# Kernel optimization log

Measured on AMD Instinct MI355X. Metric: run time of the kernel, lower is better.

Reference implementation:

```python
"""Hybrid YOCO-style decoder trunk: HGRN2 self-decoder layers followed by sliding-window GQA (with attention sinks) cross-decoder layers that all read ONE shared K/V, every layer also cross-attending into a fixed memory.

Inputs:
  x          (BATCH, SEQ, D_MODEL) float32   residual stream
  mem        (BATCH, MEM_TOKENS, D_MODEL)     memory tokens
  positions  (BATCH, SEQ) int32               absolute positions (rotary)
  plus per-layer parameters (see setup_inputs).
Output:
  (BATCH, SEQ, D_MODEL) residual stream after DEPTH layers.

Layer l (sandwich norm): h <- h + RMSNorm_post(W_out [branch_main * silu(g_main) ; branch_mem * silu(g_mem)]),
where all branch inputs come from one combined projection of RMSNorm_pre(h).
"""
import jax, jax.numpy as jnp
from jax import lax
import numpy as np

D_MODEL = 1024
BATCH = 8
SEQ = 2048
DEPTH = 4

N_A_LAYERS = DEPTH // 2
N_B_LAYERS = DEPTH - N_A_LAYERS

HG_HEADS = 8
HG_DK = 128
HG_DV = D_MODEL // HG_HEADS
HG_KEY_WIDTH = HG_HEADS * HG_DK
HG_VAL_WIDTH = HG_HEADS * HG_DV
HG_CHUNK = 64

SWA_Q_HEADS = 16
SWA_KV_HEADS = 4
SWA_GROUP = SWA_Q_HEADS // SWA_KV_HEADS
SWA_HEAD_DIM = 64
SWA_WIDTH = SWA_Q_HEADS * SWA_HEAD_DIM
SWA_KV_WIDTH = SWA_KV_HEADS * SWA_HEAD_DIM
WINDOW = 128
SWA_BLOCK = WINDOW

MEM_TOKENS = 256
MEM_HEADS = 4
MEM_HEAD_DIM = 128
MEM_WIDTH = MEM_HEADS * MEM_HEAD_DIM

ROPE_THETA = 10000.0
NORM_EPS = 1e-6

A_IN_SPLITS = (HG_KEY_WIDTH, HG_KEY_WIDTH, HG_VAL_WIDTH, HG_VAL_WIDTH, MEM_WIDTH, MEM_WIDTH)
B_IN_SPLITS = (SWA_WIDTH, SWA_WIDTH, MEM_WIDTH, MEM_WIDTH)
A_IN_WIDTH = sum(A_IN_SPLITS)
B_IN_WIDTH = sum(B_IN_SPLITS)
A_OUT_WIDTH = HG_VAL_WIDTH + MEM_WIDTH
B_OUT_WIDTH = SWA_WIDTH + MEM_WIDTH


def rms_norm(x, g):
    xf = x.astype(jnp.float32)
    y = xf * lax.rsqrt(jnp.mean(xf * xf, axis=-1, keepdims=True) + NORM_EPS)
    return (y * g.astype(jnp.float32)).astype(x.dtype)


def split_cols(z, sizes):
    return jnp.split(z, list(np.cumsum(sizes)[:-1]), axis=-1)


def rope_tables(positions, dim):
    inv_freq = ROPE_THETA ** (-jnp.arange(0, dim, 2, dtype=jnp.float32) / dim)
    ang = positions.astype(jnp.float32)[..., None] * inv_freq
    return jnp.cos(ang), jnp.sin(ang)


def apply_rope(x, cos, sin):
    xf = x.astype(jnp.float32)
    x1, x2 = jnp.split(xf, 2, axis=-1)
    c = cos[:, :, None, :]
    s = sin[:, :, None, :]
    return jnp.concatenate([x1 * c - x2 * s, x2 * c + x1 * s], axis=-1).astype(x.dtype)


def memory_attention(mq, mem_n, w_mem_kv):
    b, s, _ = mq.shape
    q = mq.reshape(b, s, MEM_HEADS, MEM_HEAD_DIM)
    kv = jnp.einsum('bmd,de->bme', mem_n, w_mem_kv)
    k, v = jnp.split(kv, 2, axis=-1)
    k = k.reshape(b, -1, MEM_HEADS, MEM_HEAD_DIM)
    v = v.reshape(b, -1, MEM_HEADS, MEM_HEAD_DIM)
    scores = jnp.einsum('bshd,bmhd->bhsm', q, k).astype(jnp.float32) * (MEM_HEAD_DIM ** -0.5)
    p = jax.nn.softmax(scores, axis=-1)
    o = jnp.einsum('bhsm,bmhd->bshd', p.astype(v.dtype), v)
    return o.reshape(b, s, MEM_WIDTH)


def hgrn2_mixer(q_pre, f_pre, i_in, lb, out_norm_g):
    """HGRN2: f = lb + (1-lb) sigmoid(f_pre); S_t = diag(f_t) S_{t-1} + (1-f_t) i_t^T; o_t = S_t^T silu(q_t).
    Chunkwise: exact intra-chunk pairwise decays, inter-chunk state carried by lax.scan.
    q_pre,f_pre [B,S,HG_KEY_WIDTH]; i_in [B,S,HG_VAL_WIDTH]; lb [HG_KEY_WIDTH] in (0,1)."""
    b, s, _ = q_pre.shape
    n_chunks = s // HG_CHUNK
    lbf = lb.astype(jnp.float32).reshape(HG_HEADS, HG_DK)
    fp = f_pre.astype(jnp.float32).reshape(b, s, HG_HEADS, HG_DK)
    log_f = jnp.logaddexp(jnp.log(lbf), jnp.log1p(-lbf) + jax.nn.log_sigmoid(fp))
    k = (1.0 - lbf) * jax.nn.sigmoid(-fp)
    q = jax.nn.silu(q_pre.astype(jnp.float32)).reshape(b, s, HG_HEADS, HG_DK)
    v = i_in.astype(jnp.float32).reshape(b, s, HG_HEADS, HG_DV)

    def to_chunks(t):
        return t.reshape(b, n_chunks, HG_CHUNK, HG_HEADS, -1).transpose(1, 0, 3, 2, 4)

    causal = jnp.tril(jnp.ones((HG_CHUNK, HG_CHUNK), dtype=bool))

    def step(state, xs):
        qc, kc, vc, lfc = xs
        cum = jnp.cumsum(lfc, axis=2)
        inter = jnp.einsum('bhtk,bhkv->bhtv', qc * jnp.exp(cum), state)
        diff = cum[:, :, :, None, :] - cum[:, :, None, :, :]
        decay = jnp.exp(jnp.where(causal[:, :, None], diff, -jnp.inf))
        scores = jnp.einsum('bhtsk,bhsk->bhts', qc[:, :, :, None, :] * decay, kc)
        intra = jnp.einsum('bhts,bhsv->bhtv', scores, vc)
        last = cum[:, :, -1, :]
        k_dec = kc * jnp.exp(last[:, :, None, :] - cum)
        state = jnp.exp(last)[..., None] * state + jnp.einsum('bhsk,bhsv->bhkv', k_dec, vc)
        return state, inter + intra

    state0 = jnp.zeros((b, HG_HEADS, HG_DK, HG_DV), jnp.float32)
    _, o = lax.scan(step, state0, (to_chunks(q), to_chunks(k), to_chunks(v), to_chunks(log_f)))
    o = o.transpose(1, 0, 3, 2, 4).reshape(b, s, HG_HEADS, HG_DV)
    o = o * lax.rsqrt(jnp.mean(o * o, axis=-1, keepdims=True) + NORM_EPS)
    o = o * out_norm_g.astype(jnp.float32).reshape(HG_HEADS, HG_DV)
    return o.reshape(b, s, HG_VAL_WIDTH).astype(q_pre.dtype)


def sliding_window_sink_attention(q, k, v, sinks):
    """Causal window-WINDOW GQA with per-head sink logits, in banded 128-blocks.
    q [B,S,HQ,dh] (roped); k,v [B,S,HKV,dh] (k roped); sinks [HQ]."""
    b, s = q.shape[:2]
    nb = s // SWA_BLOCK
    qb = q.reshape(b, nb, SWA_BLOCK, SWA_KV_HEADS, SWA_GROUP, SWA_HEAD_DIM)
    kb = k.reshape(b, nb, SWA_BLOCK, SWA_KV_HEADS, SWA_HEAD_DIM)
    vb = v.reshape(b, nb, SWA_BLOCK, SWA_KV_HEADS, SWA_HEAD_DIM)
    pad_k = jnp.zeros_like(kb[:, :1])
    pad_v = jnp.zeros_like(vb[:, :1])
    k2 = jnp.concatenate([jnp.concatenate([pad_k, kb[:, :-1]], axis=1), kb], axis=2)
    v2 = jnp.concatenate([jnp.concatenate([pad_v, vb[:, :-1]], axis=1), vb], axis=2)
    scores = jnp.einsum('bnqhgd,bnkhd->bnhgqk', qb, k2).astype(jnp.float32) * (SWA_HEAD_DIM ** -0.5)
    blk = jnp.arange(nb)[:, None, None]
    qpos = blk * SWA_BLOCK + jnp.arange(SWA_BLOCK)[None, :, None]
    kpos = (blk - 1) * SWA_BLOCK + jnp.arange(2 * SWA_BLOCK)[None, None, :]
    dist = qpos - kpos
    mask = (dist >= 0) & (dist < WINDOW) & (kpos >= 0)
    scores = jnp.where(mask[None, :, None, None], scores, -jnp.inf)
    sink = sinks.astype(jnp.float32).reshape(SWA_KV_HEADS, SWA_GROUP)[None, None, :, :, None, None]
    m = jnp.maximum(jnp.max(scores, axis=-1, keepdims=True), sink)
    p = jnp.exp(scores - m)
    p = p / (jnp.sum(p, axis=-1, keepdims=True) + jnp.exp(sink - m))
    o = jnp.einsum('bnhgqk,bnkhd->bnqhgd', p.astype(v2.dtype), v2)
    return o.reshape(b, s, SWA_WIDTH)


def shared_kv(h, kv_norm_g, w_kv_shared, cos, sin):
    b, s, _ = h.shape
    kv = jnp.einsum('bsd,de->bse', rms_norm(h, kv_norm_g), w_kv_shared)
    k, v = jnp.split(kv, 2, axis=-1)
    k = apply_rope(k.reshape(b, s, SWA_KV_HEADS, SWA_HEAD_DIM), cos, sin)
    v = v.reshape(b, s, SWA_KV_HEADS, SWA_HEAD_DIM)
    return k, v


def setup_inputs(seed: int = 0) -> dict:
    key = jax.random.key(seed)
    ks = jax.random.split(key, 20)

    def nrm(k, shape, scale):
        return jax.random.normal(k, shape, jnp.float32) * scale

    x = nrm(ks[0], (BATCH, SEQ, D_MODEL), 1.0)
    mem = nrm(ks[1], (BATCH, MEM_TOKENS, D_MODEL), 1.0)
    offsets = jax.random.randint(ks[2], (BATCH, 1), 0, 4096, dtype=jnp.int32)
    positions = offsets + jnp.arange(SEQ, dtype=jnp.int32)[None, :]
    return {
        "x": x,
        "mem": mem,
        "positions": positions,
        "pre_norm_g": 1.0 + nrm(ks[3], (DEPTH, D_MODEL), 0.02),
        "post_norm_g": 1.0 + nrm(ks[4], (DEPTH, D_MODEL), 0.02),
        "mem_norm_g": 1.0 + nrm(ks[5], (DEPTH, D_MODEL), 0.02),
        "w_mem_kv": nrm(ks[6], (DEPTH, D_MODEL, 2 * MEM_WIDTH), D_MODEL ** -0.5),
        "a_w_in": nrm(ks[7], (N_A_LAYERS, D_MODEL, A_IN_WIDTH), D_MODEL ** -0.5),
        "a_lb_logits": nrm(ks[8], (N_A_LAYERS + 1, HG_KEY_WIDTH), 0.5),
        "a_out_norm_g": 1.0 + nrm(ks[9], (N_A_LAYERS, HG_VAL_WIDTH), 0.02),
        "a_w_out": nrm(ks[10], (N_A_LAYERS, A_OUT_WIDTH, D_MODEL), A_OUT_WIDTH ** -0.5),
        "kv_norm_g": 1.0 + nrm(ks[11], (D_MODEL,), 0.02),
        "w_kv_shared": nrm(ks[12], (D_MODEL, 2 * SWA_KV_WIDTH), D_MODEL ** -0.5),
        "b_w_in": nrm(ks[13], (N_B_LAYERS, D_MODEL, B_IN_WIDTH), D_MODEL ** -0.5),
        "b_sinks": nrm(ks[14], (N_B_LAYERS, SWA_Q_HEADS), 0.5),
        "b_w_out": nrm(ks[15], (N_B_LAYERS, B_OUT_WIDTH, D_MODEL), B_OUT_WIDTH ** -0.5),
    }


def reference(x, mem, positions, pre_norm_g, post_norm_g, mem_norm_g, w_mem_kv,
              a_w_in, a_lb_logits, a_out_norm_g, a_w_out,
              kv_norm_g, w_kv_shared, b_w_in, b_sinks, b_w_out):
    b, s, _ = x.shape
    cos, sin = rope_tables(positions, SWA_HEAD_DIM)
    lb_all = jnp.cumsum(jax.nn.softmax(a_lb_logits.astype(jnp.float32), axis=0), axis=0)
    h = x
    k_sh = None
    v_sh = None
    for layer in range(DEPTH):
        xn = rms_norm(h, pre_norm_g[layer])
        mem_n = rms_norm(mem, mem_norm_g[layer])
        if layer < N_A_LAYERS:
            z = jnp.einsum('bsd,de->bse', xn, a_w_in[layer])
            q_pre, f_pre, i_in, g_main, mq, g_mem = split_cols(z, A_IN_SPLITS)
            o_main = hgrn2_mixer(q_pre, f_pre, i_in, lb_all[layer], a_out_norm_g[layer])
            o_main = o_main * jax.nn.silu(g_main)
            o_mem = memory_attention(mq, mem_n, w_mem_kv[layer]) * jax.nn.silu(g_mem)
            y = jnp.einsum('bse,ed->bsd', jnp.concatenate([o_main, o_mem], axis=-1), a_w_out[layer])
        else:
            if layer == N_A_LAYERS:
                k_sh, v_sh = shared_kv(h, kv_norm_g, w_kv_shared, cos, sin)
            j = layer - N_A_LAYERS
            z = jnp.einsum('bsd,de->bse', xn, b_w_in[j])
            q, g_main, mq, g_mem = split_cols(z, B_IN_SPLITS)
            q = apply_rope(q.reshape(b, s, SWA_Q_HEADS, SWA_HEAD_DIM), cos, sin)
            o_main = sliding_window_sink_attention(q, k_sh, v_sh, b_sinks[j]) * jax.nn.silu(g_main)
            o_mem = memory_attention(mq, mem_n, w_mem_kv[layer]) * jax.nn.silu(g_mem)
            y = jnp.einsum('bse,ed->bsd', jnp.concatenate([o_main, o_mem], axis=-1), b_w_out[j])
        h = h + rms_norm(y, post_norm_g[layer])
    return h
```

## Files before the change

### kernel.hip

```cpp
#include <hip/hip_runtime.h>
#include <hip/hip_cooperative_groups.h>
#include <cstdio>
#include <cstdint>
namespace cg = cooperative_groups;
namespace pg8 {
#define PG8_LAS __attribute__((address_space(3)))
typedef unsigned short bf16_t;
typedef short bf16x8 __attribute__((ext_vector_type(8)));
typedef float f32x4 __attribute__((ext_vector_type(4)));
typedef unsigned u32x4 __attribute__((ext_vector_type(4)));
constexpr int BM = 256, BK = 64, HALF = 128, HTB = HALF * BK * 2  , STAGE_BYTES = 8 * HTB, NXCD = 8, WGM = 8;

__host__ __device__ __forceinline__ int lds_byte(int r, int c) { const int st = (r >> 4) * 2 + (c >> 5), rr = r & 15, cc = c & 31, ob = rr * 64 + cc * 2; return st * 1024 + (ob ^ (((ob >> 9) & 1) << 5)); }
__host__ __device__ __forceinline__ void stage_rc(int b, int& R, int& C) { const int st = b / 1024, sb = b % 1024, swz = sb ^ (((sb >> 9) & 1) << 5); R = (st >> 1) * 16 + swz / 64; C = (st & 1) * 32 + (swz % 64) / 2; }
__host__ __device__ __forceinline__ int perm32(int rho) { const int n = rho >> 4, i = rho & 15; return 8 * (i >> 2) + 4 * n + (i & 3); }

struct Unit { int pm, pn; };
struct Gemm { const bf16_t* A; const bf16_t* Bt; int M, N, K, lda; };

struct StaticOrder {
    int nM, nN, nwg, G, c;
    __host__ __device__ void init(int M, int N, int G_, int c_) { nM = M / BM; nN = N / BM; nwg = nM * nN; G = G_; c = c_; }
    __host__ __device__ bool next(int i, Unit& u) const {
        const long L = (long)i * G + c; if (L >= nwg) return false;
// ... 88 lines not shown
            PG8_LDB(B0, 1, 0); PG8_SCHED; PG8_LDA(At, 1, 0); PG8_STAGE(PG8_SA(0, 1), a2 + hstepA, offA);
            PG8_WAIT_L(8); PG8_BAR; PG8_WAIT_L(0); PG8_MMA(0, 0, At, B0); PG8_BAR; PG8_SCHED;
            PG8_LDB(B1, 1, 1); PG8_STAGE(PG8_SB(1, 0), b3, offB);
            PG8_BAR; PG8_WAIT_L(0); PG8_MMA(0, 1, At, B1); PG8_BAR;
            PG8_LDA(At, 1, 1); PG8_STAGE(PG8_SA(1, 0), a3, offA);
            PG8_BAR; PG8_WAIT_L(0); PG8_MMA(1, 0, At, B0); PG8_BAR; PG8_SCHED;
            PG8_STAGE(PG8_SB(1, 1), b3 + hstepB, offB);
            PG8_WAIT_V(6); PG8_BAR; PG8_MMA(1, 1, At, B1); PG8_BAR;
            }
        }
        if constexpr (ALIGN_EPI) { if (wr == 0) PG8_BAR; }
        if constexpr (!Epi::AFTER_DRAIN) { E(acc, cur, wr, wc, fr, fq); S.done(cur); }
        if (!has_next) break;
#pragma unroll
        for (int a = 0; a < 2; ++a)
#pragma unroll
            for (int b = 0; b < 2; ++b)
#pragma unroll
                for (int m = 0; m < 4; ++m)
#pragma unroll
                    for (int n = 0; n < 2; ++n) acc[a][b][m][n] = (f32x4){0.f, 0.f, 0.f, 0.f};
        cur = nxt; cA = nA; cB = nB; ++ui;
        if constexpr (ALIGN_EPI) { if (wr == 1) PG8_BAR; }
    }
    PG8_WAIT_V(0);
    if constexpr (!ALIGN_EPI) { if (wr == 0) PG8_BAR; }
    PG8_BAR;
    if constexpr (Epi::AFTER_DRAIN) { E.fused(acc, cur, wr, wc, fr, fq, lds, wid, lane); S.done(cur); }
#undef PG8_SA
#undef PG8_SB
#undef PG8_STAGE
#undef PG8_LDA
#undef PG8_LDB
#undef PG8_MMA
#undef PG8_WAIT_V
#undef PG8_WAIT_L
#undef PG8_BAR
#undef PG8_SCHED
}
}

#define LAS __attribute__((address_space(3)))
typedef unsigned short bf16_t;
typedef short bf16x8 __attribute__((ext_vector_type(8)));
typedef float f32x4 __attribute__((ext_vector_type(4)));
typedef unsigned u32x4 __attribute__((ext_vector_type(4)));
typedef unsigned u32x2 __attribute__((ext_vector_type(2)));

constexpr int NTOK = 16384, DM = 1024, SEQ = 2048;
constexpr int A_IN = 5120, B_IN = 3072, OUT_K = 1536;
constexpr float EPS = 1e-6f;
constexpr float LOG2E = 1.4426950408889634f;
constexpr size_t MiB = 1u << 20;
constexpr size_t WS_WA_IN = 1 * MiB, WS_WA_OUT = 21 * MiB, WS_MKV = 27 * MiB, WS_XN = 43 * MiB, WS_Z = 75 * MiB, WS_END = 235 * MiB;
constexpr size_t ZT_WMEM = 0, ZT_MEMHAT = 8 * MiB;
constexpr size_t ZB_WIN0 = 96 * MiB, ZB_WIN1 = 103 * MiB, ZB_WOUT = 109 * MiB, ZB_COS = 115 * MiB, ZB_SIN = 117 * MiB, ZB_KV = 119 * MiB;
constexpr int LDS_BYTES = 147456;

#define XB_TMO      128
#define XB_XCNT(j)  (256  + 64 * (j))
#define XB_XSUB(j)  (1280 + 64 * (j))
#define XB_XGEN(j)  (2304 + 64 * (j))
#define XB_TOP      3328
#define XB_TOPGEN   3392
#define XCD_BAR_WORDS 3456
#define XB_SPIN_CAP (1u << 18)

__device__ __forceinline__ unsigned xb_ld(unsigned* p)              { return __hip_atomic_load(p, __ATOMIC_RELAXED, __HIP_MEMORY_SCOPE_AGENT); }
__device__ __forceinline__ unsigned xb_add(unsigned* p, unsigned v) { return __hip_atomic_fetch_add(p, v, __ATOMIC_RELAXED, __HIP_MEMORY_SCOPE_AGENT); }
__device__ __forceinline__ unsigned xb_xcc_id() { return (unsigned)__builtin_amdgcn_s_getreg((3 << 11) | 20) & 0xFu; }
#define XB_SPIN(cond, bar) do { unsigned _sp = 0; while (cond) { __builtin_amdgcn_s_sleep(1); \
    if ((++_sp & 255u) == 0u) { if (xb_ld(&(bar)[XB_TMO])) break; if (_sp > XB_SPIN_CAP) { atomicAdd(&(bar)[XB_TMO], 1u); break; } } } } while (0)

struct XcdBarrier {
    unsigned* bar; unsigned x;
    volatile LAS unsigned* st;
};

__device__ __forceinline__ XcdBarrier xcd_barrier_post(unsigned* bar, volatile LAS unsigned* st) {
    XcdBarrier b; b.bar = bar; b.x = xb_xcc_id(); b.st = st;
    if (threadIdx.x == 0) (void)xb_add(&bar[XB_XCNT(b.x)], 1u);
    return b;
}
__device__ __forceinline__ void xcd_barrier_complete(unsigned* bar, unsigned x, unsigned& nloc, unsigned& nx) {
    const unsigned G = gridDim.x * gridDim.y * gridDim.z;
    unsigned sum, cnt, mine, sp = 0u;
    for (;;) {
        sum = 0u; cnt = 0u; mine = 0u;
#pragma unroll
        for (unsigned j = 0; j < 16; ++j) { const unsigned c = xb_ld(&bar[XB_XCNT(j)]); sum += c; cnt += (c > 0u) ? 1u : 0u; mine = (j == x) ? c : mine; }
        if (sum == G) break;
        __builtin_amdgcn_s_sleep(1);
        if ((++sp & 255u) == 0u) { if (xb_ld(&bar[XB_TMO])) break; if (sp > XB_SPIN_CAP) { atomicAdd(&bar[XB_TMO], 1u); break; } }
    }
    nloc = mine > 0u ? mine : 1u; nx = cnt > 0u ? cnt : 1u;
}

__device__ __forceinline__ void xcd_barrier(const XcdBarrier& b) {
    asm volatile("s_waitcnt vmcnt(0)" ::: "memory");
    __syncthreads();
    if (threadIdx.x == 0) {
        unsigned* bar = b.bar;
        __builtin_amdgcn_s_waitcnt(0);
        unsigned nloc = b.st[0], nx = b.st[1];
        if (nloc == 0u) { xcd_barrier_complete(bar, b.x, nloc, nx); b.st[0] = nloc; b.st[1] = nx; }
        const unsigned old = xb_add(&bar[XB_XSUB(b.x)], 1u);
        const unsigned gen = old / nloc;
// ... 174 lines not shown
__device__ __forceinline__ void vt_scatter(LAS unsigned char* vt_base, int vstr, u32x4 v) {
    LAS unsigned short* p = (LAS unsigned short*)vt_base; const int s = vstr >> 1;
    p[0 * s] = (unsigned short)(v.x & 0xffffu); p[1 * s] = (unsigned short)(v.x >> 16); p[2 * s] = (unsigned short)(v.y & 0xffffu); p[3 * s] = (unsigned short)(v.y >> 16);
    p[4 * s] = (unsigned short)(v.z & 0xffffu); p[5 * s] = (unsigned short)(v.z >> 16); p[6 * s] = (unsigned short)(v.w & 0xffffu); p[7 * s] = (unsigned short)(v.w >> 16);
}
__device__ __forceinline__ void mem_unit(LAS unsigned char* lds, int u, int l, const bf16_t* MKV, bf16_t* Z, int ldz, int qcol, int gcol, int tid, bool dry) {
    constexpr int D = 128, NK = 256, KSTR = (D + 8) * 2, VSTR = (NK + 8) * 2;
    LAS unsigned char* Kl = lds; LAS unsigned char* VT = lds + NK * KSTR;
    const int tile = u >> 2, hm = u & 3, b = tile >> 3;
    const bf16_t* kv = MKV + (size_t)(b * 256) * 4096 + l * 1024 + hm * 128;
#pragma unroll 4
    for (int i = 0; i < 8; ++i) {
        const int p = tid + 512 * i, key = p >> 4, c8 = p & 15;
        const u32x4 kq = *(const u32x4*)(kv + (size_t)key * 4096 + c8 * 8);
        const u32x4 vq = *(const u32x4*)(kv + (size_t)key * 4096 + 512 + c8 * 8);
        *(LAS u32x4*)(Kl + key * KSTR + c8 * 16) = kq;
        vt_scatter(VT + (c8 * 8) * VSTR + key * 2, VSTR, vq);
    }
    __syncthreads();
    const int w = tid >> 6, lane = tid & 63, c = lane & 15, g = lane >> 4;
    const float sc2 = 0.08838834764831845f * LOG2E;
#pragma unroll 1
    for (int rt = 0; rt < 2; ++rt) {
        const int tok = tile * 256 + w * 32 + rt * 16 + c;
        bf16_t* row = Z + (size_t)tok * ldz;
        attn_rowtile2<D, NK, false>(Kl, VT, row + qcol + hm * 128, row + gcol + hm * 128, row + qcol + hm * 128, sc2, 0.f, 0, false, c, g, dry);
    }
    __syncthreads();
}
__device__ __forceinline__ void swa_unit(LAS unsigned char* lds, int u, const bf16_t* KV, bf16_t* Z, const float* sinks, int tid, bool dry) {
    constexpr int D = 64, NK = 256, KSTR = (D + 8) * 2, VSTR = (NK + 8) * 2;
    LAS unsigned char* Kl = lds; LAS unsigned char* VT = lds + NK * KSTR;
    const int nb = u & 15, kvh = (u >> 4) & 3, b = u >> 6;
#pragma unroll
    for (int i = 0; i < 4; ++i) {
        const int p = tid + 512 * i, key = p >> 3, c8 = p & 7, pos = (nb - 1) * 128 + key;
        u32x4 kq = {0u, 0u, 0u, 0u}, vq = {0u, 0u, 0u, 0u};
        if (pos >= 0) { const bf16_t* src = KV + (size_t)(b * SEQ + pos) * 512 + kvh * 64 + c8 * 8; kq = *(const u32x4*)src; vq = *(const u32x4*)(src + 256); }
        *(LAS u32x4*)(Kl + key * KSTR + c8 * 16) = kq;
        vt_scatter(VT + (c8 * 8) * VSTR + key * 2, VSTR, vq);
    }
    __syncthreads();
    const int w = tid >> 6, lane = tid & 63, c = lane & 15, g = lane >> 4;
    const int hq = kvh * 4 + (w >> 1);
    const float sink2 = sinks[hq] * LOG2E;
#pragma unroll 1
    for (int rt = 0; rt < 4; ++rt) {
        const int i = (w & 1) * 64 + rt * 16 + c;
        bf16_t* row = Z + (size_t)(b * SEQ + nb * 128 + i) * B_IN;
        attn_rowtile2<D, NK, true>(Kl, VT, row + hq * 64, row + 1024 + hq * 64, row + 1024 + hq * 64, 0.125f * LOG2E, sink2, i, nb == 0, c, g, dry);
    }
    __syncthreads();
}
__device__ __forceinline__ void hgrn_unit(LAS unsigned char* lds, bf16_t* Zb, int h, int layer, const float* lblog, const float* gnorm, int tid, bool dry) {
    constexpr int L_RAWQ = 0, L_RAWF = 16384, L_OBUF = 0, L_RAWG = 32768, L_VT = 49152, L_QH = 67584, L_QT = 84992, L_KT = 102400, L_KHT = 119808, L_P15 = 144384;
    constexpr int VTS = 144, QS = 272;
    const int lane = tid & 63, w = tid >> 6, c = lane & 15, g = lane >> 4;
    const int kc = tid & 127, blk = tid >> 7;
    float lbv;
    { const int chn = h * 128 + kc; const float a0 = lblog[chn], a1 = lblog[1024 + chn], a2 = lblog[2048 + chn]; const float mx = fmaxf(a0, fmaxf(a1, a2));
      const float e0 = expf(a0 - mx), e1 = expf(a1 - mx), e2 = expf(a2 - mx); lbv = (layer == 0 ? e0 : e0 + e1) / (e0 + e1 + e2); }
    const float oml = 1.0f - lbv;
    const int t4 = tid >> 3, vs = (tid & 7) * 16;
    f32x4 gn[4];
#pragma unroll
    for (int i = 0; i < 4; ++i) gn[i] = *(const f32x4*)(gnorm + vs + 4 * i);
    f32x4 S[8];
#pragma unroll
    for (int i = 0; i < 8; ++i) S[i] = (f32x4){0.f, 0.f, 0.f, 0.f};
    u32x4 rq[2], rf[2], rv[2], rg[2];
    const bf16_t* zh = Zb + h * 128;
#pragma unroll
    for (int i = 0; i < 2; ++i) { const int p = tid + 512 * i, row = p >> 4, c8 = p & 15; const bf16_t* src = zh + (size_t)row * A_IN + c8 * 8;
        rq[i] = *(const u32x4*)src; rf[i] = *(const u32x4*)(src + 1024); rv[i] = *(const u32x4*)(src + 2048); rg[i] = *(const u32x4*)(src + 3072); }
#pragma unroll 1
    for (int ch = 0; ch < 32; ++ch) {
#pragma unroll
        for (int i = 0; i < 2; ++i) { const int p = tid + 512 * i, row = p >> 4, c8 = p & 15;
            *(LAS u32x4*)(lds + L_RAWQ + row * 256 + c8 * 16) = rq[i]; *(LAS u32x4*)(lds + L_RAWF + row * 256 + c8 * 16) = rf[i]; *(LAS u32x4*)(lds + L_RAWG + row * 256 + c8 * 16) = rg[i];
            vt_scatter(lds + L_VT + (c8 * 8) * VTS + row * 2, VTS, rv[i]); }
        if (ch + 1 < 32) {
#pragma unroll
            for (int i = 0; i < 2; ++i) { const int p = tid + 512 * i, row = p >> 4, c8 = p & 15; const bf16_t* src = zh + (size_t)((ch + 1) * 64 + row) * A_IN + c8 * 8;
                rq[i] = *(const u32x4*)src; rf[i] = *(const u32x4*)(src + 1024); rv[i] = *(const u32x4*)(src + 2048); rg[i] = *(const u32x4*)(src + 3072); }
        }
        __syncthreads();
        {
            float P[16], kk[16], qs[16]; float run = 1.0f;
            const LAS unsigned short* rF = (const LAS unsigned short*)(lds + L_RAWF) + (16 * blk) * 128 + kc;
            const LAS unsigned short* rQ = (const LAS unsigned short*)(lds + L_RAWQ) + (16 * blk) * 128 + kc;
#pragma unroll
            for (int s = 0; s < 16; ++s) {
                float fp = bf2f(rF[s * 128]); const float qp = bf2f(rQ[s * 128]);
                fp = fminf(fmaxf(fp, -30.f), 30.f);
                const float e = fast_exp2(-fp * LOG2E), sg = fast_rcp(1.0f + e);
                const float f = lbv + oml * sg; run *= f; P[s] = fmaxf(run, 1e-30f); kk[s] = oml * (e * sg);
                qs[s] = silu_f(qp);
            }
            const float P7 = P[7], P15 = P[15], iP7 = fast_rcp(P7), r157 = P15 * iP7;
            LAS unsigned short* qh = (LAS unsigned short*)(lds + L_QH) + (16 * blk) * (QS / 2) + kc;
            LAS unsigned short* qt = (LAS unsigned short*)(lds + L_QT) + (16 * blk) * (QS / 2) + kc;
            LAS unsigned short* kt = (LAS unsigned short*)(lds + L_KT) + (16 * blk) * (QS / 2) + kc;
            float khv[16];
#pragma unroll
            for (int s = 0; s < 16; ++s) {
                const float qhv = qs[s] * P[s], qtv = qhv * iP7, ktv = kk[s] * P7 * fast_rcp(P[s]);
                khv[s] = ktv * r157;
                qh[s * (QS / 2)] = (unsigned short)pk2(qhv, qhv); qt[s * (QS / 2)] = (unsigned short)pk2(qtv, qtv); kt[s * (QS / 2)] = (unsigned short)pk2(ktv, ktv);
            }
            u32x4 k0, k1; k0.x = pk2(khv[0], khv[1]); k0.y = pk2(khv[2], khv[3]); k0.z = pk2(khv[4], khv[5]); k0.w = pk2(khv[6], khv[7]);
            k1.x = pk2(khv[8], khv[9]); k1.y = pk2(khv[10], khv[11]); k1.z = pk2(khv[12], khv[13]); k1.w = pk2(khv[14], khv[15]);
            *(LAS u32x4*)(lds + L_KHT + (blk * 128 + kc) * 48) = k0; *(LAS u32x4*)(lds + L_KHT + (blk * 128 + kc) * 48 + 16) = k1;
            *(LAS float*)(lds + L_P15 + (blk * 128 + kc) * 4) = P15;
        }
        __syncthreads();
#pragma unroll 1
        for (int b2 = 0; b2 < 4; ++b2) {
            const int tb = 16 * b2;
            f32x4 aS = {0.f, 0.f, 0.f, 0.f};
#pragma unroll
            for (int k4 = 0; k4 < 4; ++k4) {
                const bf16x8 a = *(const LAS bf16x8*)(lds + L_KT + (tb + c) * QS + k4 * 64 + g * 16);
                const bf16x8 b = *(const LAS bf16x8*)(lds + L_QT + (tb + c) * QS + k4 * 64 + g * 16);
                aS = mfma16(a, b, aS);
            }
#pragma unroll
            for (int r = 0; r < 4; ++r) if (4 * g + r > c) aS[r] = 0.f;
            u32x4 pw; pw.x = pk2(aS[0], aS[1]); pw.y = pk2(aS[2], aS[3]); pw.z = 0u; pw.w = 0u;
            const u32x2 vv = *(const LAS u32x2*)(lds + L_VT + (16 * w + c) * VTS + (tb + 4 * g) * 2);
            u32x4 vw; vw.x = vv.x; vw.y = vv.y; vw.z = 0u; vw.w = 0u;
            f32x4 aO = mfma16(__builtin_bit_cast(bf16x8, pw), __builtin_bit_cast(bf16x8, vw), (f32x4){0.f, 0.f, 0.f, 0.f});
#pragma unroll
            for (int k4 = 0; k4 < 4; ++k4) {
                const LAS unsigned char* qp = lds + L_QH + (tb + c) * QS + (32 * k4 + 4 * g) * 2;
                const u32x2 q0 = *(const LAS u32x2*)qp, q1 = *(const LAS u32x2*)(qp + 32);
                u32x4 qa; qa.x = q0.x; qa.y = q0.y; qa.z = q1.x; qa.w = q1.y;
                u32x4 sb; sb.x = pk2(S[2 * k4][0], S[2 * k4][1]); sb.y = pk2(S[2 * k4][2], S[2 * k4][3]); sb.z = pk2(S[2 * k4 + 1][0], S[2 * k4 + 1][1]); sb.w = pk2(S[2 * k4 + 1][2], S[2 * k4 + 1][3]);
                aO = mfma16(__builtin_bit_cast(bf16x8, qa), __builtin_bit_cast(bf16x8, sb), aO);
            }
#pragma unroll
            for (int r = 0; r < 4; ++r) *(LAS float*)(lds + L_OBUF + ((tb + 4 * g + r) * 128 + 16 * w + c) * 4) = aO[r];
            u32x4 vb = {0u, 0u, 0u, 0u};
            if (g < 2) vb = *(const LAS u32x4*)(lds + L_VT + (16 * w + c) * VTS + (tb + 8 * g) * 2);
#pragma unroll
            for (int kt = 0; kt < 8; ++kt) {
                const f32x4 p = *(const LAS f32x4*)(lds + L_P15 + (b2 * 128 + 16 * kt + 4 * g) * 4);
                u32x4 ka = {0u, 0u, 0u, 0u};
                if (g < 2) ka = *(const LAS u32x4*)(lds + L_KHT + (b2 * 128 + 16 * kt + c) * 48 + g * 16);
                S[kt] = mfma16(__builtin_bit_cast(bf16x8, ka), __builtin_bit_cast(bf16x8, vb), S[kt] * p);
            }
        }
        __syncthreads();
        {
            f32x4 o[4]; float ss = 0.f;
#pragma unroll
            for (int i = 0; i < 4; ++i) { o[i] = *(const LAS f32x4*)(lds + L_OBUF + (t4 * 128 + vs + 4 * i) * 4); ss += (o[i][0] * o[i][0] + o[i][1] * o[i][1]) + (o[i][2] * o[i][2] + o[i][3] * o[i][3]); }
            ss += __shfl_xor(ss, 1); ss += __shfl_xor(ss, 2); ss += __shfl_xor(ss, 4);
            const float r = 1.0f / sqrtf(ss * (1.0f / 128.0f) + EPS);
            const u32x4 ga = *(const LAS u32x4*)(lds + L_RAWG + t4 * 256 + vs * 2), gb = *(const LAS u32x4*)(lds + L_RAWG + t4 * 256 + vs * 2 + 16);
            const unsigned gwv[8] = {ga.x, ga.y, ga.z, ga.w, gb.x, gb.y, gb.z, gb.w};
            unsigned ow[8];
#pragma unroll
            for (int i = 0; i < 8; ++i) {
                const float g0 = __uint_as_float(gwv[i] << 16), g1 = __uint_as_float(gwv[i] & 0xffff0000u);
                const float o0 = o[i >> 1][(i & 1) * 2], o1 = o[i >> 1][(i & 1) * 2 + 1];
                const float n0 = gn[i >> 1][(i & 1) * 2], n1 = gn[i >> 1][(i & 1) * 2 + 1];
                ow[i] = pk2(o0 * r * n0 * silu_f(g0), o1 * r * n1 * silu_f(g1));
            }
            bf16_t* dst = Zb + (size_t)(ch * 64 + t4) * A_IN + 3072 + h * 128 + vs;
            u32x4 w0, w1; w0.x = ow[0]; w0.y = ow[1]; w0.z = ow[2]; w0.w = ow[3]; w1.x = ow[4]; w1.y = ow[5]; w1.z = ow[6]; w1.w = ow[7];
            if (!dry) { *(u32x4*)dst = w0; *(u32x4*)(dst + 8) = w1; }
        }
        __syncthreads();
    }
}

struct Args { const float* in[16]; float* out; unsigned char* ws; int ph_lo, ph_hi, probe, pad; };
constexpr int N_PHASES = 18;

__global__ void __launch_bounds__(512, 2) fwd_kernel(Args a) {
    extern __shared__ __attribute__((aligned(16))) unsigned char lds_raw[];
    LAS unsigned char* lds = (LAS unsigned char*)lds_raw;
    cg::grid_group grid = cg::this_grid();
    const int G = gridDim.x, bx = blockIdx.x;
    unsigned char* ws = a.ws;
    bf16_t* Z = (bf16_t*)(ws + WS_Z); bf16_t* XN = (bf16_t*)(ws + WS_XN); bf16_t* MKV = (bf16_t*)(ws + WS_MKV);

    volatile LAS unsigned* bst = (volatile LAS unsigned*)(lds + LDS_BYTES - 64);
    if (threadIdx.x < 2) bst[threadIdx.x] = 0u;
    __syncthreads();
    const XcdBarrier xbar = xcd_barrier_post((unsigned*)ws, bst);
#pragma unroll 1
    for (int ph = a.ph_lo; ph < a.ph_hi; ++ph) {
        const int l = (ph - 2) >> 2, sub = (ph - 2) & 3;
        const bool is_gemm = (ph == 1) || (ph >= 2 && (sub == 0 || sub == 2));
        const int cls = (ph <= 1) ? 6 : (sub == 0 ? 1 : (sub == 2 ? 2 : (sub == 1 ? (l < 2 ? 3 : 4) : 5)));
        const int nrep = (a.probe == cls) ? 2 : 1;
#pragma unroll 1
        for (int rep = 0; rep < nrep; ++rep) {
        const bool dry = rep + 1 < nrep;
        int tid = threadIdx.x; asm volatile("" : "+v"(tid));
        const int lane = tid & 63, wave = __builtin_amdgcn_readfirstlane(tid >> 6);
        const int gw = bx * 8 + wave, NGW = G * 8;
        LAS float* scr = (LAS float*)(lds + wave * 16384);
        if (ph == 0) {
            constexpr int I_IN = 16 * 160, I_OUT = 24 * 32, I_MEM = 16 * 32, NIT = 2 * I_IN + 2 * I_OUT + 4 * I_MEM;
            for (int it = gw; it < NIT; it += NGW) {
                int r = it;
                if (r < 2 * I_IN) { const int li = r / I_IN; r -= li * I_IN;
                    transpose_item(a.in[7] + (size_t)li * DM * A_IN, DM, A_IN, (bf16_t*)(ws + WS_WA_IN) + (size_t)li * A_IN * DM, 0, a.in[3] + li * DM, 0, scr, r, lane); continue; }
                r -= 2 * I_IN;
                if (r < 2 * I_OUT) { const int li = r / I_OUT; r -= li * I_OUT;
                    transpose_item(a.in[10] + (size_t)li * OUT_K * DM, OUT_K, DM, (bf16_t*)(ws + WS_WA_OUT) + (size_t)li * DM * OUT_K, 0, nullptr, 0, scr, r, lane); continue; }
                r -= 2 * I_OUT;
                { const int li = r / I_MEM; r -= li * I_MEM;
                    transpose_item(a.in[6] + (size_t)li * DM * 1024, DM, 1024, (bf16_t*)(ws + WS_Z + ZT_WMEM), li * 1024, a.in[5] + li * DM, 0, scr, r, lane); }
            }
            for (int m = gw; m < NTOK; m += NGW) xhat_row(a.in[0] + (size_t)m * DM, XN + (size_t)m * DM, lane);
            for (int m = gw; m < 2048; m += NGW) xhat_row(a.in[1] + (size_t)m * DM, (bf16_t*)(ws + WS_Z + ZT_MEMHAT) + (size_t)m * DM, lane);
        } else if (is_gemm) {
            pg8::Gemm gm; EpiGen E; E.mode = 0; E.wsz = ws + WS_Z;
            if (ph == 1) { gm.A = (const bf16_t*)(ws + WS_Z + ZT_MEMHAT); gm.Bt = (const bf16_t*)(ws + WS_Z + ZT_WMEM); gm.M = 2048; gm.N = 4096; gm.K = 1024; gm.lda = 1024; E.O = MKV; E.ldc = 4096; }
            else if (sub == 0) {
                gm.A = XN; gm.M = NTOK; gm.K = DM; gm.lda = DM; E.O = Z;
                if (l < 2) { gm.Bt = (const bf16_t*)(ws + WS_WA_IN) + (size_t)l * A_IN * DM; gm.N = A_IN; E.ldc = A_IN; }
                else { gm.Bt = (const bf16_t*)(ws + WS_Z + (l == 2 ? ZB_WIN0 : ZB_WIN1)); gm.N = (l == 2) ? 3584 : 3072; E.ldc = B_IN; E.mode = 1; }
            } else {
                gm.M = NTOK; gm.N = DM; gm.K = OUT_K; E.O = XN; E.ldc = DM;
                if (l < 2) { gm.A = Z + 3072; gm.lda = A_IN; gm.Bt = (const bf16_t*)(ws + WS_WA_OUT) + (size_t)l * DM * OUT_K; }
                else { gm.A = Z + 1024; gm.lda = B_IN; gm.Bt = (const bf16_t*)(ws + WS_Z + ZB_WOUT) + (size_t)(l - 2) * DM * OUT_K; }
            }
            pg8::StaticOrder S; S.init(gm.M, gm.N, G, bx);
            if (gm.K == 1024) pg8::gemm_phase<EpiGen, pg8::StaticOrder, true, true, 1024, 1024>(lds, gm, S, E);
            else if (gm.lda == A_IN) pg8::gemm_phase<EpiGen, pg8::StaticOrder, true, true, 1536, A_IN>(lds, gm, S, E);
            else pg8::gemm_phase<EpiGen, pg8::StaticOrder, true, true, 1536, B_IN>(lds, gm, S, E);
        } else if (sub == 1) {
            if (l < 2) {
                if (bx < 64) hgrn_unit(lds, Z + (size_t)(bx >> 3) * SEQ * A_IN, bx & 7, l, a.in[8], a.in[9] + l * 1024 + (bx & 7) * 128, tid, dry);
                else for (int u = bx - 64; u < 256; u += G - 64) mem_unit(lds, u, l, MKV, Z, A_IN, 4096, 4608, tid, dry);
            } else {
                for (int u = bx; u < 768; u += G) {
                    if (u < 512) swa_unit(lds, u, (const bf16_t*)(ws + WS_Z + ZB_KV), Z, a.in[14] + (l - 2) * 16, tid, dry);
                    else mem_unit(lds, u - 512, l, MKV, Z, B_IN, 2048, 2560, tid, dry);
                }
            }
        } else {
            const float* hin = (l == 0) ? a.in[0] : a.out;
            for (int m = gw; m < NTOK; m += NGW) norm_row(XN + (size_t)m * DM, hin + (size_t)m * DM, a.in[4] + l * DM, a.out + (size_t)m * DM, XN + (size_t)m * DM, l < 3, lane, dry);
            if (l == 1) {
                constexpr int I_BIN = 16 * 96, I_KV = 16 * 16, I_OUT = 24 * 32, NIT = 2 * I_BIN + I_KV + 2 * I_OUT;
                for (int it = gw; it < NIT; it += NGW) {
                    int r = it;
                    if (r < I_BIN) { transpose_item(a.in[13], DM, B_IN, (bf16_t*)(ws + WS_Z + ZB_WIN0), 0, a.in[3] + 2 * DM, 1024, scr, r, lane); continue; } r -= I_BIN;
                    if (r < I_KV) { transpose_item(a.in[12], DM, 512, (bf16_t*)(ws + WS_Z + ZB_WIN0), 3072, a.in[11], 256, scr, r, lane); continue; } r -= I_KV;
                    if (r < I_BIN) { transpose_item(a.in[13] + (size_t)DM * B_IN, DM, B_IN, (bf16_t*)(ws + WS_Z + ZB_WIN1), 0, a.in[3] + 3 * DM, 1024, scr, r, lane); continue; } r -= I_BIN;
                    { const int li = r / I_OUT; r -= li * I_OUT;
                      transpose_item(a.in[15] + (size_t)li * OUT_K * DM, OUT_K, DM, (bf16_t*)(ws + WS_Z + ZB_WOUT) + (size_t)li * DM * OUT_K, 0, nullptr, 0, scr, r, lane); }
                }
                const int* pos = (const int*)a.in[2]; float* cT = (float*)(ws + WS_Z + ZB_COS); float* sT = (float*)(ws + WS_Z + ZB_SIN);
                for (int e = bx * 512 + tid; e < NTOK * 32; e += G * 512) {
                    const int i = e & 31; const float inv_freq = exp2f(-(float)(2 * i) * (13.287712379549449f / 64.0f));
                    const float ang = (float)pos[e >> 5] * inv_freq;
                    cT[e] = cosf(ang); sT[e] = sinf(ang);
                }
            }
        }
        }
        if (ph + 1 < a.ph_hi) { if (a.probe == 99) grid.sync(); else xcd_barrier(xbar); }
    }
}

#ifndef MK_PER_PHASE
#define MK_PER_PHASE 0
#endif
#define MK_PROBE 0
extern "C" void kernel_launch(void* const* d_in, const int* in_sizes, int n_in, void* d_out, int out_size, void* d_ws, size_t ws_size, hipStream_t stream) {
    static int grid = 0;
    if (grid == 0) {
        if (n_in != 16 || ws_size < WS_END) { fprintf(stderr, "kernel_launch: unexpected n_in %d / ws %zu\n", n_in, ws_size); grid = -1; return; }
        if (hipFuncSetAttribute((const void*)fwd_kernel, hipFuncAttributeMaxDynamicSharedMemorySize, LDS_BYTES) != hipSuccess) { fprintf(stderr, "hipFuncSetAttribute failed\n"); grid = -1; return; }
        int dev = 0, cus = 0, per_cu = 0;
        hipGetDevice(&dev); hipDeviceGetAttribute(&cus, hipDeviceAttributeMultiprocessorCount, dev);
        hipOccupancyMaxActiveBlocksPerMultiprocessor(&per_cu, (const void*)fwd_kernel, 512, LDS_BYTES);
        (void)hipGetLastError();
        grid = 256;
        if (per_cu < 1 || cus < 256) fprintf(stderr, "kernel_launch: occupancy %d x %d CUs < 256 workgroups\n", per_cu, cus);
    }
    if (grid < 0) return;
    if (hipMemsetAsync(d_ws, 0, 16384, stream) != hipSuccess) { fprintf(stderr, "memset failed\n"); return; }
    Args a{};
    for (int i = 0; i < 16; ++i) a.in[i] = (const float*)d_in[i];
    a.out = (float*)d_out; a.ws = (unsigned char*)d_ws;
#if MK_PER_PHASE
    for (int ph = 0; ph < N_PHASES; ++ph) { a.ph_lo = ph; a.ph_hi = ph + 1; hipLaunchKernelGGL(fwd_kernel, dim3(grid), dim3(512), LDS_BYTES, stream, a); }
#else
    a.ph_lo = 0; a.ph_hi = N_PHASES; a.probe = MK_PROBE;
    void* args[] = {&a};
// ... 5 lines not shown
```

Before: 1.807 ms.

## Split HGRN2 recurrence into sequence segments with a state-only prepass phase

Splits each HGRN2 (batch, head) scan into four 512-token segments. A new phase computes only each segment's end state and decay product into workspace, overlapped with memory attention. The following phase lets every segment combine the earlier segment states and run its own output pass. This raises HGRN parallelism from 64 blocks to 256 work units, at the cost of an extra grid-wide phase, redundant state computation, and extra workspace traffic. It also restructures the decay math with a suffix product and splits the MFMA accumulation into two chains.

```diff
diff --git a/kernel.hip b/kernel.hip
--- a/kernel.hip
+++ b/kernel.hip
@@ -164,7 +164,7 @@
 constexpr float EPS = 1e-6f;
 constexpr float LOG2E = 1.4426950408889634f;
 constexpr size_t MiB = 1u << 20;
-constexpr size_t WS_WA_IN = 1 * MiB, WS_WA_OUT = 21 * MiB, WS_MKV = 27 * MiB, WS_XN = 43 * MiB, WS_Z = 75 * MiB, WS_END = 235 * MiB;
+constexpr size_t WS_WA_IN = 1 * MiB, WS_WA_OUT = 21 * MiB, WS_MKV = 27 * MiB, WS_XN = 43 * MiB, WS_Z = 75 * MiB, WS_SBUF = 236 * MiB, WS_DBUF = 252 * MiB, WS_END = 253 * MiB;
 constexpr size_t ZT_WMEM = 0, ZT_MEMHAT = 8 * MiB;
 constexpr size_t ZB_WIN0 = 96 * MiB, ZB_WIN1 = 103 * MiB, ZB_WOUT = 109 * MiB, ZB_COS = 115 * MiB, ZB_SIN = 117 * MiB, ZB_KV = 119 * MiB;
 constexpr int LDS_BYTES = 147456;
@@ -445,7 +445,8 @@
     }
     __syncthreads();
 }
-__device__ __forceinline__ void hgrn_unit(LAS unsigned char* lds, bf16_t* Zb, int h, int layer, const float* lblog, const float* gnorm, int tid, bool dry) {
+__device__ __forceinline__ void hgrn_unit(LAS unsigned char* lds, bf16_t* Zb, int h, int layer, const float* lblog, const float* gnorm, int tid, bool dry,
+                                          int seg, bool state_only, float* Sb  , float* Db  ) {
     constexpr int L_RAWQ = 0, L_RAWF = 16384, L_OBUF = 0, L_RAWG = 32768, L_VT = 49152, L_QH = 67584, L_QT = 84992, L_KT = 102400, L_KHT = 119808, L_P15 = 144384;
     constexpr int VTS = 144, QS = 272;
     const int lane = tid & 63, w = tid >> 6, c = lane & 15, g = lane >> 4;
@@ -455,84 +456,111 @@
       const float e0 = expf(a0 - mx), e1 = expf(a1 - mx), e2 = expf(a2 - mx); lbv = (layer == 0 ? e0 : e0 + e1) / (e0 + e1 + e2); }
     const float oml = 1.0f - lbv;
     const int t4 = tid >> 3, vs = (tid & 7) * 16;
-    f32x4 gn[4];
-#pragma unroll
-    for (int i = 0; i < 4; ++i) gn[i] = *(const f32x4*)(gnorm + vs + 4 * i);
     f32x4 S[8];
 #pragma unroll
     for (int i = 0; i < 8; ++i) S[i] = (f32x4){0.f, 0.f, 0.f, 0.f};
+    if (!state_only) {
+#pragma unroll 1
+        for (int j = 0; j < seg; ++j) {
+            const float* sj = Sb + (size_t)j * 16384; const float* dj = Db + j * 512;
+            if (tid < 128) *(LAS float*)(lds + L_P15 + tid * 4) = (dj[tid] * dj[128 + tid]) * (dj[256 + tid] * dj[384 + tid]);
+            __syncthreads();
+#pragma unroll
+            for (int kt = 0; kt < 8; ++kt) {
+                const f32x4 d4 = *(const LAS f32x4*)(lds + L_P15 + (16 * kt + 4 * g) * 4);
+                S[kt] = S[kt] * d4 + *(const f32x4*)(sj + tid * 32 + kt * 4);
+            }
+            __syncthreads();
+        }
+    }
+    float dprod = 1.0f;
     u32x4 rq[2], rf[2], rv[2], rg[2];
-    const bf16_t* zh = Zb + h * 128;
+    const bf16_t* zh = Zb + (size_t)(seg * 512) * A_IN + h * 128;
 #pragma unroll
     for (int i = 0; i < 2; ++i) { const int p = tid + 512 * i, row = p >> 4, c8 = p & 15; const bf16_t* src = zh + (size_t)row * A_IN + c8 * 8;
-        rq[i] = *(const u32x4*)src; rf[i] = *(const u32x4*)(src + 1024); rv[i] = *(const u32x4*)(src + 2048); rg[i] = *(const u32x4*)(src + 3072); }
+        rf[i] = *(const u32x4*)(src + 1024); rv[i] = *(const u32x4*)(src + 2048);
+        if (!state_only) { rq[i] = *(const u32x4*)src; rg[i] = *(const u32x4*)(src + 3072); } else { rq[i] = rf[i]; rg[i] = rf[i]; } }
 #pragma unroll 1
-    for (int ch = 0; ch < 32; ++ch) {
+    for (int ch = 0; ch < 8; ++ch) {
 #pragma unroll
         for (int i = 0; i < 2; ++i) { const int p = tid + 512 * i, row = p >> 4, c8 = p & 15;
-            *(LAS u32x4*)(lds + L_RAWQ + row * 256 + c8 * 16) = rq[i]; *(LAS u32x4*)(lds + L_RAWF + row * 256 + c8 * 16) = rf[i]; *(LAS u32x4*)(lds + L_RAWG + row * 256 + c8 * 16) = rg[i];
+            *(LAS u32x4*)(lds + L_RAWF + row * 256 + c8 * 16) = rf[i];
+            if (!state_only) { *(LAS u32x4*)(lds + L_RAWQ + row * 256 + c8 * 16) = rq[i]; *(LAS u32x4*)(lds + L_RAWG + row * 256 + c8 * 16) = rg[i]; }
             vt_scatter(lds + L_VT + (c8 * 8) * VTS + row * 2, VTS, rv[i]); }
-        if (ch + 1 < 32) {
+        if (ch + 1 < 8) {
 #pragma unroll
             for (int i = 0; i < 2; ++i) { const int p = tid + 512 * i, row = p >> 4, c8 = p & 15; const bf16_t* src = zh + (size_t)((ch + 1) * 64 + row) * A_IN + c8 * 8;
-                rq[i] = *(const u32x4*)src; rf[i] = *(const u32x4*)(src + 1024); rv[i] = *(const u32x4*)(src + 2048); rg[i] = *(const u32x4*)(src + 3072); }
+                rf[i] = *(const u32x4*)(src + 1024); rv[i] = *(const u32x4*)(src + 2048);
+                if (!state_only) { rq[i] = *(const u32x4*)src; rg[i] = *(const u32x4*)(src + 3072); } }
         }
         __syncthreads();
         {
-            float P[16], kk[16], qs[16]; float run = 1.0f;
+            float f[16], kh[16];
             const LAS unsigned short* rF = (const LAS unsigned short*)(lds + L_RAWF) + (16 * blk) * 128 + kc;
-            const LAS unsigned short* rQ = (const LAS unsigned short*)(lds + L_RAWQ) + (16 * blk) * 128 + kc;
 #pragma unroll
             for (int s = 0; s < 16; ++s) {
-                float fp = bf2f(rF[s * 128]); const float qp = bf2f(rQ[s * 128]);
-                fp = fminf(fmaxf(fp, -30.f), 30.f);
+                float fp = bf2f(rF[s * 128]); fp = fminf(fmaxf(fp, -30.f), 30.f);
                 const float e = fast_exp2(-fp * LOG2E), sg = fast_rcp(1.0f + e);
-                const float f = lbv + oml * sg; run *= f; P[s] = fmaxf(run, 1e-30f); kk[s] = oml * (e * sg);
-                qs[s] = silu_f(qp);
-            }
-            const float P7 = P[7], P15 = P[15], iP7 = fast_rcp(P7), r157 = P15 * iP7;
-            LAS unsigned short* qh = (LAS unsigned short*)(lds + L_QH) + (16 * blk) * (QS / 2) + kc;
-            LAS unsigned short* qt = (LAS unsigned short*)(lds + L_QT) + (16 * blk) * (QS / 2) + kc;
-            LAS unsigned short* kt = (LAS unsigned short*)(lds + L_KT) + (16 * blk) * (QS / 2) + kc;
-            float khv[16];
-#pragma unroll
-            for (int s = 0; s < 16; ++s) {
-                const float qhv = qs[s] * P[s], qtv = qhv * iP7, ktv = kk[s] * P7 * fast_rcp(P[s]);
-                khv[s] = ktv * r157;
-                qh[s * (QS / 2)] = (unsigned short)pk2(qhv, qhv); qt[s * (QS / 2)] = (unsigned short)pk2(qtv, qtv); kt[s * (QS / 2)] = (unsigned short)pk2(ktv, ktv);
-            }
-            u32x4 k0, k1; k0.x = pk2(khv[0], khv[1]); k0.y = pk2(khv[2], khv[3]); k0.z = pk2(khv[4], khv[5]); k0.w = pk2(khv[6], khv[7]);
-            k1.x = pk2(khv[8], khv[9]); k1.y = pk2(khv[10], khv[11]); k1.z = pk2(khv[12], khv[13]); k1.w = pk2(khv[14], khv[15]);
+                f[s] = lbv + oml * sg; kh[s] = oml * (e * sg);
+            }
+            float suf = 1.0f;
+#pragma unroll
+            for (int s = 15; s >= 0; --s) { kh[s] *= suf; suf *= f[s]; }
+            const float P15 = fmaxf(suf, 1e-30f);
+            dprod *= P15;
+            u32x4 k0, k1; k0.x = pk2(kh[0], kh[1]); k0.y = pk2(kh[2], kh[3]); k0.z = pk2(kh[4], kh[5]); k0.w = pk2(kh[6], kh[7]);
+            k1.x = pk2(kh[8], kh[9]); k1.y = pk2(kh[10], kh[11]); k1.z = pk2(kh[12], kh[13]); k1.w = pk2(kh[14], kh[15]);
             *(LAS u32x4*)(lds + L_KHT + (blk * 128 + kc) * 48) = k0; *(LAS u32x4*)(lds + L_KHT + (blk * 128 + kc) * 48 + 16) = k1;
             *(LAS float*)(lds + L_P15 + (blk * 128 + kc) * 4) = P15;
+            if (!state_only) {
+                const LAS unsigned short* rQ = (const LAS unsigned short*)(lds + L_RAWQ) + (16 * blk) * 128 + kc;
+                float run = 1.0f;
+#pragma unroll
+                for (int s = 0; s < 16; ++s) { run *= f[s]; f[s] = run; }
+                const float P7 = fmaxf(f[7], 1e-30f), iP7 = fast_rcp(P7), c1 = P7 * fast_rcp(P15);
+                LAS unsigned short* qh = (LAS unsigned short*)(lds + L_QH) + (16 * blk) * (QS / 2) + kc;
+                LAS unsigned short* qt = (LAS unsigned short*)(lds + L_QT) + (16 * blk) * (QS / 2) + kc;
+                LAS unsigned short* kt = (LAS unsigned short*)(lds + L_KT) + (16 * blk) * (QS / 2) + kc;
+#pragma unroll
+                for (int s = 0; s < 16; ++s) {
+                    const float qhv = silu_f(bf2f(rQ[s * 128])) * f[s], qtv = qhv * iP7, ktv = kh[s] * c1;
+                    const unsigned w01 = pk2(qhv, qtv), w2 = pk2(ktv, ktv);
+                    qh[s * (QS / 2)] = (unsigned short)w01; qt[s * (QS / 2)] = (unsigned short)(w01 >> 16); kt[s * (QS / 2)] = (unsigned short)w2;
+                }
+            }
         }
         __syncthreads();
 #pragma unroll 1
         for (int b2 = 0; b2 < 4; ++b2) {
             const int tb = 16 * b2;
-            f32x4 aS = {0.f, 0.f, 0.f, 0.f};
-#pragma unroll
-            for (int k4 = 0; k4 < 4; ++k4) {
-                const bf16x8 a = *(const LAS bf16x8*)(lds + L_KT + (tb + c) * QS + k4 * 64 + g * 16);
-                const bf16x8 b = *(const LAS bf16x8*)(lds + L_QT + (tb + c) * QS + k4 * 64 + g * 16);
-                aS = mfma16(a, b, aS);
-            }
-#pragma unroll
-            for (int r = 0; r < 4; ++r) if (4 * g + r > c) aS[r] = 0.f;
-            u32x4 pw; pw.x = pk2(aS[0], aS[1]); pw.y = pk2(aS[2], aS[3]); pw.z = 0u; pw.w = 0u;
-            const u32x2 vv = *(const LAS u32x2*)(lds + L_VT + (16 * w + c) * VTS + (tb + 4 * g) * 2);
-            u32x4 vw; vw.x = vv.x; vw.y = vv.y; vw.z = 0u; vw.w = 0u;
-            f32x4 aO = mfma16(__builtin_bit_cast(bf16x8, pw), __builtin_bit_cast(bf16x8, vw), (f32x4){0.f, 0.f, 0.f, 0.f});
-#pragma unroll
-            for (int k4 = 0; k4 < 4; ++k4) {
-                const LAS unsigned char* qp = lds + L_QH + (tb + c) * QS + (32 * k4 + 4 * g) * 2;
-                const u32x2 q0 = *(const LAS u32x2*)qp, q1 = *(const LAS u32x2*)(qp + 32);
-                u32x4 qa; qa.x = q0.x; qa.y = q0.y; qa.z = q1.x; qa.w = q1.y;
-                u32x4 sb; sb.x = pk2(S[2 * k4][0], S[2 * k4][1]); sb.y = pk2(S[2 * k4][2], S[2 * k4][3]); sb.z = pk2(S[2 * k4 + 1][0], S[2 * k4 + 1][1]); sb.w = pk2(S[2 * k4 + 1][2], S[2 * k4 + 1][3]);
-                aO = mfma16(__builtin_bit_cast(bf16x8, qa), __builtin_bit_cast(bf16x8, sb), aO);
-            }
-#pragma unroll
-            for (int r = 0; r < 4; ++r) *(LAS float*)(lds + L_OBUF + ((tb + 4 * g + r) * 128 + 16 * w + c) * 4) = aO[r];
+            if (!state_only) {
+                f32x4 aS = {0.f, 0.f, 0.f, 0.f};
+#pragma unroll
+                for (int k4 = 0; k4 < 4; ++k4) {
+                    const bf16x8 a = *(const LAS bf16x8*)(lds + L_KT + (tb + c) * QS + k4 * 64 + g * 16);
+                    const bf16x8 b = *(const LAS bf16x8*)(lds + L_QT + (tb + c) * QS + k4 * 64 + g * 16);
+                    aS = mfma16(a, b, aS);
+                }
+#pragma unroll
+                for (int r = 0; r < 4; ++r) if (4 * g + r > c) aS[r] = 0.f;
+                u32x4 pw; pw.x = pk2(aS[0], aS[1]); pw.y = pk2(aS[2], aS[3]); pw.z = 0u; pw.w = 0u;
+                const u32x2 vv = *(const LAS u32x2*)(lds + L_VT + (16 * w + c) * VTS + (tb + 4 * g) * 2);
+                u32x4 vw; vw.x = vv.x; vw.y = vv.y; vw.z = 0u; vw.w = 0u;
+                f32x4 aO = mfma16(__builtin_bit_cast(bf16x8, pw), __builtin_bit_cast(bf16x8, vw), (f32x4){0.f, 0.f, 0.f, 0.f});
+                f32x4 aO2 = {0.f, 0.f, 0.f, 0.f};
+#pragma unroll
+                for (int k4 = 0; k4 < 4; ++k4) {
+                    const LAS unsigned char* qp = lds + L_QH + (tb + c) * QS + (32 * k4 + 4 * g) * 2;
+                    const u32x2 q0 = *(const LAS u32x2*)qp, q1 = *(const LAS u32x2*)(qp + 32);
+                    u32x4 qa; qa.x = q0.x; qa.y = q0.y; qa.z = q1.x; qa.w = q1.y;
+                    u32x4 sb; sb.x = pk2(S[2 * k4][0], S[2 * k4][1]); sb.y = pk2(S[2 * k4][2], S[2 * k4][3]); sb.z = pk2(S[2 * k4 + 1][0], S[2 * k4 + 1][1]); sb.w = pk2(S[2 * k4 + 1][2], S[2 * k4 + 1][3]);
+                    if (k4 & 1) aO2 = mfma16(__builtin_bit_cast(bf16x8, qa), __builtin_bit_cast(bf16x8, sb), aO2);
+                    else aO = mfma16(__builtin_bit_cast(bf16x8, qa), __builtin_bit_cast(bf16x8, sb), aO);
+                }
+                aO = aO + aO2;
+#pragma unroll
+                for (int r = 0; r < 4; ++r) *(LAS float*)(lds + L_OBUF + ((tb + 4 * g + r) * 128 + 16 * w + c) * 4) = aO[r];
+            }
             u32x4 vb = {0u, 0u, 0u, 0u};
             if (g < 2) vb = *(const LAS u32x4*)(lds + L_VT + (16 * w + c) * VTS + (tb + 8 * g) * 2);
 #pragma unroll
@@ -544,7 +572,7 @@
             }
         }
         __syncthreads();
-        {
+        if (!state_only) {
             f32x4 o[4]; float ss = 0.f;
 #pragma unroll
             for (int i = 0; i < 4; ++i) { o[i] = *(const LAS f32x4*)(lds + L_OBUF + (t4 * 128 + vs + 4 * i) * 4); ss += (o[i][0] * o[i][0] + o[i][1] * o[i][1]) + (o[i][2] * o[i][2] + o[i][3] * o[i][3]); }
@@ -557,19 +585,26 @@
             for (int i = 0; i < 8; ++i) {
                 const float g0 = __uint_as_float(gwv[i] << 16), g1 = __uint_as_float(gwv[i] & 0xffff0000u);
                 const float o0 = o[i >> 1][(i & 1) * 2], o1 = o[i >> 1][(i & 1) * 2 + 1];
-                const float n0 = gn[i >> 1][(i & 1) * 2], n1 = gn[i >> 1][(i & 1) * 2 + 1];
+                const f32x4 gn = *(const f32x4*)(gnorm + vs + 4 * (i >> 1));
+                const float n0 = gn[(i & 1) * 2], n1 = gn[(i & 1) * 2 + 1];
                 ow[i] = pk2(o0 * r * n0 * silu_f(g0), o1 * r * n1 * silu_f(g1));
             }
-            bf16_t* dst = Zb + (size_t)(ch * 64 + t4) * A_IN + 3072 + h * 128 + vs;
+            bf16_t* dst = Zb + (size_t)(seg * 512 + ch * 64 + t4) * A_IN + 3072 + h * 128 + vs;
             u32x4 w0, w1; w0.x = ow[0]; w0.y = ow[1]; w0.z = ow[2]; w0.w = ow[3]; w1.x = ow[4]; w1.y = ow[5]; w1.z = ow[6]; w1.w = ow[7];
             if (!dry) { *(u32x4*)dst = w0; *(u32x4*)(dst + 8) = w1; }
-        }
-        __syncthreads();
+            __syncthreads();
+        }
+    }
+    if (state_only && !dry) {
+        float* sj = Sb + (size_t)seg * 16384;
+#pragma unroll
+        for (int kt = 0; kt < 8; ++kt) *(f32x4*)(sj + tid * 32 + kt * 4) = S[kt];
+        Db[seg * 512 + blk * 128 + kc] = dprod;
     }
 }
 
 struct Args { const float* in[16]; float* out; unsigned char* ws; int ph_lo, ph_hi, probe, pad; };
-constexpr int N_PHASES = 18;
+constexpr int N_PHASES = 20;
 
 __global__ void __launch_bounds__(512, 2) fwd_kernel(Args a) {
     extern __shared__ __attribute__((aligned(16))) unsigned char lds_raw[];
@@ -585,9 +620,12 @@
     const XcdBarrier xbar = xcd_barrier_post((unsigned*)ws, bst);
 #pragma unroll 1
     for (int ph = a.ph_lo; ph < a.ph_hi; ++ph) {
-        const int l = (ph - 2) >> 2, sub = (ph - 2) & 3;
-        const bool is_gemm = (ph == 1) || (ph >= 2 && (sub == 0 || sub == 2));
-        const int cls = (ph <= 1) ? 6 : (sub == 0 ? 1 : (sub == 2 ? 2 : (sub == 1 ? (l < 2 ? 3 : 4) : 5)));
+        int kind, l;
+        if (ph < 2) { kind = ph; l = 0; }
+        else if (ph < 12) { l = (ph - 2) / 5; const int s5 = (ph - 2) % 5; kind = (s5 == 0) ? 2 : (s5 == 1) ? 3 : (s5 == 2) ? 4 : (s5 == 3) ? 5 : 6; }
+        else { l = 2 + ((ph - 12) >> 2); const int s4 = (ph - 12) & 3; kind = (s4 == 0) ? 2 : (s4 == 1) ? 7 : (s4 == 2) ? 5 : 6; }
+        const bool is_gemm = (kind == 1) || (kind == 2) || (kind == 5);
+        const int cls = (kind <= 1) ? 6 : (kind == 2) ? 1 : (kind == 5) ? 2 : (kind == 3) ? 3 : (kind == 4) ? 8 : (kind == 7) ? 4 : 5;
         const int nrep = (a.probe == cls) ? 2 : 1;
 #pragma unroll 1
         for (int rep = 0; rep < nrep; ++rep) {
@@ -614,7 +652,7 @@
         } else if (is_gemm) {
             pg8::Gemm gm; EpiGen E; E.mode = 0; E.wsz = ws + WS_Z;
             if (ph == 1) { gm.A = (const bf16_t*)(ws + WS_Z + ZT_MEMHAT); gm.Bt = (const bf16_t*)(ws + WS_Z + ZT_WMEM); gm.M = 2048; gm.N = 4096; gm.K = 1024; gm.lda = 1024; E.O = MKV; E.ldc = 4096; }
-            else if (sub == 0) {
+            else if (kind == 2) {
                 gm.A = XN; gm.M = NTOK; gm.K = DM; gm.lda = DM; E.O = Z;
                 if (l < 2) { gm.Bt = (const bf16_t*)(ws + WS_WA_IN) + (size_t)l * A_IN * DM; gm.N = A_IN; E.ldc = A_IN; }
                 else { gm.Bt = (const bf16_t*)(ws + WS_Z + (l == 2 ? ZB_WIN0 : ZB_WIN1)); gm.N = (l == 2) ? 3584 : 3072; E.ldc = B_IN; E.mode = 1; }
@@ -627,15 +665,18 @@
             if (gm.K == 1024) pg8::gemm_phase<EpiGen, pg8::StaticOrder, true, true, 1024, 1024>(lds, gm, S, E);
             else if (gm.lda == A_IN) pg8::gemm_phase<EpiGen, pg8::StaticOrder, true, true, 1536, A_IN>(lds, gm, S, E);
             else pg8::gemm_phase<EpiGen, pg8::StaticOrder, true, true, 1536, B_IN>(lds, gm, S, E);
-        } else if (sub == 1) {
-            if (l < 2) {
-                if (bx < 64) hgrn_unit(lds, Z + (size_t)(bx >> 3) * SEQ * A_IN, bx & 7, l, a.in[8], a.in[9] + l * 1024 + (bx & 7) * 128, tid, dry);
-                else for (int u = bx - 64; u < 256; u += G - 64) mem_unit(lds, u, l, MKV, Z, A_IN, 4096, 4608, tid, dry);
-            } else {
-                for (int u = bx; u < 768; u += G) {
-                    if (u < 512) swa_unit(lds, u, (const bf16_t*)(ws + WS_Z + ZB_KV), Z, a.in[14] + (l - 2) * 16, tid, dry);
-                    else mem_unit(lds, u - 512, l, MKV, Z, B_IN, 2048, 2560, tid, dry);
-                }
+        } else if (kind == 3 || kind == 4) {
+            if (kind == 3) for (int u = bx; u < 256; u += G) mem_unit(lds, u, l, MKV, Z, A_IN, 4096, 4608, tid, dry);
+            for (int u = bx; u < 256; u += G) {
+                const int seg = u & 3, bh = u >> 2;
+                if (kind == 4 || seg < 3)
+                    hgrn_unit(lds, Z + (size_t)(bh >> 3) * SEQ * A_IN, bh & 7, l, a.in[8], a.in[9] + l * 1024 + (bh & 7) * 128, tid, dry, seg, kind == 3,
+                              (float*)(ws + WS_SBUF) + (size_t)bh * 65536, (float*)(ws + WS_DBUF) + (size_t)bh * 2048);
+            }
+        } else if (kind == 7) {
+            for (int u = bx; u < 768; u += G) {
+                if (u < 512) swa_unit(lds, u, (const bf16_t*)(ws + WS_Z + ZB_KV), Z, a.in[14] + (l - 2) * 16, tid, dry);
+                else mem_unit(lds, u - 512, l, MKV, Z, B_IN, 2048, 2560, tid, dry);
             }
         } else {
             const float* hin = (l == 0) ? a.in[0] : a.out;
```

After: 1.549 ms. 14.2% less time.
